# Kernel tuning notes

Measured on AMD Instinct MI355X. Metric: run time of the kernel, lower is better.

## Reference

```python
import jax, jax.numpy as jnp
from jax import lax

D_MODEL = 2048
BATCH = 2
SEQ = 16384
DEPTH = 2

GRID_W = 64
CTX_LEN = 256
HEAD_DIM = 128
HALF_DIM = HEAD_DIM // 2
AXIS_FREQS = HEAD_DIM // 4
ROPE_THETA = 10000.0
N_HEADS_A = 8
N_KV_A = 2
N_HEADS_B = 8
N_KV_B = 2
G_A = N_HEADS_A // N_KV_A
G_B = N_HEADS_B // N_KV_B
Q_BLOCK = 128
WINDOW = 128
BAND = Q_BLOCK + 2 * WINDOW
ATTN_SCALE = HEAD_DIM ** -0.5
NEG_INF = -1e30
Q_W = (N_HEADS_A + N_HEADS_B) * HEAD_DIM
KV_A_W = N_KV_A * HEAD_DIM
KV_B_W = N_KV_B * HEAD_DIM
KV_W = 2 * KV_A_W + 2 * KV_B_W
ATTN_WIDTH = Q_W
EVEN_IN = Q_W + KV_W + ATTN_WIDTH
POOL_WIDTH = D_MODEL
POOL_SIZES = (2, 4, 8, 16)
N_POOL_GROUPS = len(POOL_SIZES)
POOL_GROUP = POOL_WIDTH // N_POOL_GROUPS
ODD_IN = 2 * POOL_WIDTH
EPS = 1e-6
N_EVEN = (DEPTH + 1) // 2
N_ODD = DEPTH // 2


def _rmsnorm(x, g):
    xf = x.astype(jnp.float32)
    y = xf * lax.rsqrt(jnp.mean(xf * xf, axis=-1, keepdims=True) + EPS)
    return (y * g.astype(jnp.float32)).astype(x.dtype)


def _modulation(cvec, w, b):
    m = jax.nn.silu(cvec) @ w + b
    m = m[..., None, :]
    return m[..., :D_MODEL], m[..., D_MODEL:2 * D_MODEL], m[..., 2 * D_MODEL:]


def _axial_rope(rows):
    row = jnp.broadcast_to(jnp.arange(rows)[:, None], (rows, GRID_W)).reshape(-1).astype(jnp.float32)
    col = jnp.broadcast_to(jnp.arange(GRID_W)[None, :], (rows, GRID_W)).reshape(-1).astype(jnp.float32)
    inv = ROPE_THETA ** (-jnp.arange(AXIS_FREQS, dtype=jnp.float32) / AXIS_FREQS)
    ang = jnp.concatenate([row[:, None] * inv, col[:, None] * inv], axis=-1)
    return jnp.cos(ang), jnp.sin(ang)


def _rope(x, cos, sin):
    shape = (cos.shape[0],) + (1,) * (x.ndim - 3) + (cos.shape[1],)
    cos = cos.reshape(shape)
    sin = sin.reshape(shape)
    xf = x.astype(jnp.float32)
    x1, x2 = xf[..., :HALF_DIM], xf[..., HALF_DIM:]
    return jnp.concatenate([x1 * cos - x2 * sin, x2 * cos + x1 * sin], axis=-1).astype(x.dtype)


def _split_kv(kv):
    B, L = kv.shape[:2]
    kA = kv[..., :KV_A_W].reshape(B, L, N_KV_A, HEAD_DIM)
    vA = kv[..., KV_A_W:2 * KV_A_W].reshape(B, L, N_KV_A, HEAD_DIM)
    kB = kv[..., 2 * KV_A_W:2 * KV_A_W + KV_B_W].reshape(B, L, N_KV_B, HEAD_DIM)
    vB = kv[..., 2 * KV_A_W + KV_B_W:].reshape(B, L, N_KV_B, HEAD_DIM)
    return kA, vA, kB, vB


def _split_q(q):
    B, L = q.shape[:2]
    q = q.reshape(B, L, N_HEADS_A + N_HEADS_B, HEAD_DIM)
    qA = q[:, :, :N_HEADS_A].reshape(B, L, N_KV_A, G_A, HEAD_DIM)
    qB = q[:, :, N_HEADS_A:].reshape(B, L, N_KV_B, G_B, HEAD_DIM)
    return qA, qB


def _dense_attention(q, k, v):
    B, L = q.shape[:2]
    nb = L // Q_BLOCK

    def block(n):
        qb = lax.dynamic_slice_in_dim(q, n * Q_BLOCK, Q_BLOCK, axis=1)
        s = jnp.einsum('bqkgd,bskd->bkgqs', qb, k).astype(jnp.float32) * ATTN_SCALE
        p = jax.nn.softmax(s, axis=-1).astype(v.dtype)
        return jnp.einsum('bkgqs,bskd->bqkgd', p, v)

    o = lax.map(block, jnp.arange(nb))
    return jnp.moveaxis(o, 0, 1).reshape(B, L, -1)


def _window_attention(q, k, v, kc, vc, sink):
    B, L, KV, G, _ = q.shape
    C = kc.shape[1]
    nb = L // Q_BLOCK
    pad = ((0, 0), (WINDOW, WINDOW), (0, 0), (0, 0))
    kp = jnp.pad(k, pad)
    vp = jnp.pad(v, pad)
    sink_l = sink.astype(jnp.float32).reshape(1, KV, G, 1, 1)

    def block(n):
        start = n * Q_BLOCK
        qb = lax.dynamic_slice_in_dim(q, start, Q_BLOCK, axis=1)
        kb = lax.dynamic_slice_in_dim(kp, start, BAND, axis=1)
        vb = lax.dynamic_slice_in_dim(vp, start, BAND, axis=1)
        qpos = start + jnp.arange(Q_BLOCK)
        kpos = start - WINDOW + jnp.arange(BAND)
        valid = (jnp.abs(kpos[None, :] - qpos[:, None]) <= WINDOW) & (kpos >= 0)[None, :] & (kpos < L)[None, :]
        s_band = jnp.einsum('bqkgd,bjkd->bkgqj', qb, kb).astype(jnp.float32) * ATTN_SCALE
        s_band = jnp.where(valid, s_band, NEG_INF)
        s_ctx = jnp.einsum('bqkgd,bckd->bkgqc', qb, kc).astype(jnp.float32) * ATTN_SCALE
        s_sink = jnp.broadcast_to(sink_l, s_ctx.shape[:-1] + (1,))
        p = jax.nn.softmax(jnp.concatenate([s_band, s_ctx, s_sink], axis=-1), axis=-1).astype(v.dtype)
        return (jnp.einsum('bkgqj,bjkd->bqkgd', p[..., :BAND], vb)
                + jnp.einsum('bkgqc,bckd->bqkgd', p[..., BAND:BAND + C], vc))

    o = lax.map(block, jnp.arange(nb))
    return jnp.moveaxis(o, 0, 1).reshape(B, L, -1)


def _ctx_attention(q, k, v, sink=None):
    B, C = q.shape[:2]
    s = jnp.einsum('bqkgd,bckd->bkgqc', q, k).astype(jnp.float32) * ATTN_SCALE
    if sink is not None:
        KV, G = q.shape[2], q.shape[3]
        s_sink = jnp.broadcast_to(sink.astype(jnp.float32).reshape(1, KV, G, 1, 1), s.shape[:-1] + (1,))
        p = jax.nn.softmax(jnp.concatenate([s, s_sink], axis=-1), axis=-1)[..., :C]
    else:
        p = jax.nn.softmax(s, axis=-1)
    return jnp.einsum('bkgqc,bckd->bqkgd', p.astype(v.dtype), v).reshape(B, C, -1)


def _attention_layer(x, ctx, cos, sin, c, c_ctx, mod_w, mod_b, pre_g, post_g, w_in, q_norm, k_norm, sink, w_out, need_ctx_out):
    shift, scale, gate = _modulation(c, mod_w, mod_b)
    shift_c, scale_c, gate_c = _modulation(c_ctx, mod_w, mod_b)
    h = _rmsnorm(x, pre_g) * (1 + scale) + shift
    hc = _rmsnorm(ctx, pre_g) * (1 + scale_c) + shift_c

    proj = h @ w_in
    qA, qB = _split_q(proj[..., :Q_W])
    kA, vA, kB, vB = _split_kv(proj[..., Q_W:Q_W + KV_W])
    z = proj[..., Q_W + KV_W:]

    kA_c, vA_c, kB_c, vB_c = _split_kv(hc @ w_in[:, Q_W:Q_W + KV_W])
    kA_c = _rmsnorm(kA_c, k_norm)

    qA = _rope(_rmsnorm(qA, q_norm), cos, sin)
    kA = _rope(_rmsnorm(kA, k_norm), cos, sin)
    outA = _dense_attention(qA, jnp.concatenate([kA, kA_c], axis=1), jnp.concatenate([vA, vA_c], axis=1))

    outB = _window_attention(_rope(qB, cos, sin), _rope(kB, cos, sin), vB, kB_c, vB_c, sink)

    y = jnp.concatenate([outA, outB], axis=-1) * jax.nn.silu(z)
    x = x + gate * _rmsnorm(y @ w_out, post_g)

    if need_ctx_out:
        qA_c, qB_c = _split_q(hc @ w_in[:, :Q_W])
        z_c = hc @ w_in[:, Q_W + KV_W:]
        oA_c = _ctx_attention(_rmsnorm(qA_c, q_norm), kA_c, vA_c)
        oB_c = _ctx_attention(qB_c, kB_c, vB_c, sink)
        yc = jnp.concatenate([oA_c, oB_c], axis=-1) * jax.nn.silu(z_c)
        ctx = ctx + gate_c * _rmsnorm(yc @ w_out, post_g)
    return x, ctx


def _multiscale_pool(u, pool_w, pool_scale):
    B, L, _ = u.shape
    uf = u.astype(jnp.float32)
    cs = jnp.concatenate([jnp.zeros_like(uf[:, :1]), lax.cumsum(uf, axis=1)], axis=1)
    t = jnp.arange(L)
    outs = []
    for g, w in enumerate(POOL_SIZES):
        lo = jnp.clip(t - w // 2, 0, L)
        hi = jnp.clip(t + w // 2, 0, L)
        csg = cs[..., g * POOL_GROUP:(g + 1) * POOL_GROUP]
        mean = (jnp.take(csg, hi, axis=1) - jnp.take(csg, lo, axis=1)) / (hi - lo).astype(jnp.float32)[:, None]
        outs.append(mean - uf[..., g * POOL_GROUP:(g + 1) * POOL_GROUP])
    pooled = jnp.stack(outs, axis=2).astype(u.dtype)
    mixed = jnp.einsum('blgc,gcd->blgd', pooled, pool_w).reshape(B, L, POOL_WIDTH)
    return mixed * pool_scale


def _pool_layer(x, ctx, c, c_ctx, mod_w, mod_b, pre_g, post_g, w_in, pool_w, pool_scale, w_out, need_ctx_out):
    shift, scale, gate = _modulation(c, mod_w, mod_b)
    h = _rmsnorm(x, pre_g) * (1 + scale) + shift
    proj = h @ w_in
    y = _multiscale_pool(proj[..., :POOL_WIDTH], pool_w, pool_scale) * jax.nn.silu(proj[..., POOL_WIDTH:])
    x = x + gate * _rmsnorm(y @ w_out, post_g)
    if need_ctx_out:
        shift_c, scale_c, gate_c = _modulation(c_ctx, mod_w, mod_b)
        hc = _rmsnorm(ctx, pre_g) * (1 + scale_c) + shift_c
        pc = hc @ w_in
        yc = _multiscale_pool(pc[..., :POOL_WIDTH], pool_w, pool_scale) * jax.nn.silu(pc[..., POOL_WIDTH:])
        ctx = ctx + gate_c * _rmsnorm(yc @ w_out, post_g)
    return x, ctx


def setup_inputs(seed: int = 0) -> dict:
    key = jax.random.key(seed)
    ks = jax.random.split(key, 24)
    f32 = jnp.float32

    def nrm(k, shape, s):
        return jax.random.normal(k, shape, f32) * s

    return {
        'x': nrm(ks[0], (BATCH, SEQ, D_MODEL), 1.0),
        'c': nrm(ks[1], (BATCH, D_MODEL), 1.0),
        'ctx': nrm(ks[2], (BATCH, CTX_LEN, D_MODEL), 1.0),
        'c_ctx': nrm(ks[3], (D_MODEL,), 1.0),
        'ev_mod_w': nrm(ks[4], (N_EVEN, D_MODEL, 3 * D_MODEL), 0.5 * D_MODEL ** -0.5),
        'ev_mod_b': nrm(ks[5], (N_EVEN, 3 * D_MODEL), 0.02),
        'ev_pre_g': 1.0 + nrm(ks[6], (N_EVEN, D_MODEL), 0.05),
        'ev_post_g': 1.0 + nrm(ks[7], (N_EVEN, D_MODEL), 0.05),
        'ev_w_in': nrm(ks[8], (N_EVEN, D_MODEL, EVEN_IN), D_MODEL ** -0.5),
        'ev_q_norm': 1.0 + nrm(ks[9], (N_EVEN, HEAD_DIM), 0.05),
        'ev_k_norm': 1.0 + nrm(ks[10], (N_EVEN, HEAD_DIM), 0.05),
        'ev_sink': nrm(ks[11], (N_EVEN, N_HEADS_B), 0.5),
# ... rest of the reference not shown
```

## Files before the change

### kernel.hip

```cpp
#include <hip/hip_runtime.h>
#include <hip/hip_cooperative_groups.h>
#include <cstdio>
#include <cstdint>
#include <cmath>
namespace cg = cooperative_groups;

#define LAS __attribute__((address_space(3)))
typedef unsigned short bf16_t;
typedef short bf16x8 __attribute__((ext_vector_type(8)));
typedef short s16x4 __attribute__((ext_vector_type(4)));
typedef float f32x4 __attribute__((ext_vector_type(4)));
typedef float f32x16 __attribute__((ext_vector_type(16)));
typedef unsigned u32x4 __attribute__((ext_vector_type(4)));
typedef unsigned u32x2 __attribute__((ext_vector_type(2)));

__device__ __forceinline__ unsigned cvt_pk_bf16(float lo, float hi) { unsigned r; asm volatile("v_cvt_pk_bf16_f32 %0, %1, %2" : "=v"(r) : "v"(lo), "v"(hi)); return r; }
__device__ __forceinline__ float bf_lo(unsigned w) { return __uint_as_float(w << 16); }
__device__ __forceinline__ float bf_hi(unsigned w) { return __uint_as_float(w & 0xffff0000u); }
__device__ __forceinline__ float bf2f(bf16_t h) { return __uint_as_float(((unsigned)h) << 16); }
__device__ __forceinline__ float silu_f(float v) { return v * __builtin_amdgcn_rcpf(1.f + __builtin_amdgcn_exp2f(-v * 1.4426950408889634f)); }

constexpr int DM = 2048, NB = 2, SEQ = 16384, CTX = 256, HD = 128;
constexpr int MLAT = NB * SEQ;
constexpr int MALL = MLAT + NB * CTX;
// ... 99 lines not shown
    } else {
        PG8_STAGE(PG8_SB(0, 0), cB, voffB); PG8_STAGE(PG8_SA(0, 0), cA, voffA); PG8_STAGE(PG8_SB(0, 1), cB + hstepB, voffB); PG8_STAGE(PG8_SA(0, 1), cA + hstepA, voffA);
        if (wr == 1) PG8_BAR;
        PG8_WAIT_V(4); PG8_BAR;
        PG8_STAGE(PG8_SB(1, 0), cB + kstep, voffB); PG8_STAGE(PG8_SA(1, 0), cA + kstep, voffA); PG8_STAGE(PG8_SB(1, 1), cB + hstepB + kstep, voffB);
        PG8_WAIT_V(6); PG8_BAR;
    }
    for (;;) {
        const bool has_next = S.next(ui + 1, nxt);
        const char* nA = has_next ? (const char*)g.A + (size_t)nxt.pm * tstepA + (size_t)(nxt.pn / g.gdiv) * (size_t)K * 2 : cA; const char* nB = has_next ? (const char*)g.Bt + (size_t)nxt.pn * tstepB : cB;
        for (int t = 0; t < nt; t += 2) {
            const bool last = (t == nt - 2);
            const char* a1 = cA + (size_t)(t + 1) * kstep;
            const char* a2 = last ? nA : cA + (size_t)(t + 2) * kstep; const char* b2 = last ? nB : cB + (size_t)(t + 2) * kstep;
            const char* a3 = a2 + kstep; const char* b3 = b2 + kstep;
            if (last && has_next) S.a_ready(nxt);
            if constexpr (SP2) {
            PG8_LDB(B0, 0, 0); PG8_LDB(B1, 0, 1); PG8_SCHED; PG8_LDA(At, 0, 0); PG8_STAGE(PG8_SA(1, 1), a1 + hstepA, voffA);
            PG8_WAIT_V(8); PG8_WAIT_L(0); PG8_BAR; PG8_MMA(0, 0, At, B0); PG8_MMA(0, 1, At, B1); PG8_BAR; PG8_SCHED;
            PG8_LDA(At, 0, 1); PG8_STAGE(PG8_SB(0, 0), b2, voffB); PG8_STAGE(PG8_SB(0, 1), b2 + hstepB, voffB); PG8_STAGE(PG8_SA(0, 0), a2, voffA);
            PG8_WAIT_V(8); PG8_WAIT_L(0); PG8_BAR; PG8_MMA(1, 0, At, B0); PG8_MMA(1, 1, At, B1); PG8_BAR; PG8_SCHED;
            PG8_LDB(B0, 1, 0); PG8_LDB(B1, 1, 1); PG8_SCHED; PG8_LDA(At, 1, 0); PG8_STAGE(PG8_SA(0, 1), a2 + hstepA, voffA);
            PG8_WAIT_V(8); PG8_WAIT_L(0); PG8_BAR; PG8_MMA(0, 0, At, B0); PG8_MMA(0, 1, At, B1); PG8_BAR; PG8_SCHED;
            PG8_LDA(At, 1, 1); PG8_STAGE(PG8_SB(1, 0), b3, voffB); PG8_STAGE(PG8_SB(1, 1), b3 + hstepB, voffB); PG8_STAGE(PG8_SA(1, 0), a3, voffA);
            PG8_WAIT_V(8); PG8_WAIT_L(0); PG8_BAR; PG8_MMA(1, 0, At, B0); PG8_MMA(1, 1, At, B1); PG8_BAR; PG8_SCHED;
            } else {
            PG8_LDB(B0, 0, 0); PG8_SCHED; PG8_LDA(At, 0, 0); PG8_STAGE(PG8_SA(1, 1), a1 + hstepA, voffA);
            PG8_WAIT_L(8); PG8_BAR; PG8_WAIT_L(0); PG8_MMA(0, 0, At, B0); PG8_BAR; PG8_SCHED;
            PG8_LDB(B1, 0, 1); PG8_STAGE(PG8_SB(0, 0), b2, voffB);
            PG8_BAR; PG8_WAIT_L(0); PG8_MMA(0, 1, At, B1); PG8_BAR;
            PG8_LDA(At, 0, 1); PG8_STAGE(PG8_SA(0, 0), a2, voffA);
            PG8_BAR; PG8_WAIT_L(0); PG8_MMA(1, 0, At, B0); PG8_BAR; PG8_SCHED;
            PG8_STAGE(PG8_SB(0, 1), b2 + hstepB, voffB);
            PG8_WAIT_V(6); PG8_BAR; PG8_MMA(1, 1, At, B1); PG8_BAR;
            PG8_LDB(B0, 1, 0); PG8_SCHED; PG8_LDA(At, 1, 0); PG8_STAGE(PG8_SA(0, 1), a2 + hstepA, voffA);
            PG8_WAIT_L(8); PG8_BAR; PG8_WAIT_L(0); PG8_MMA(0, 0, At, B0); PG8_BAR; PG8_SCHED;
            PG8_LDB(B1, 1, 1); PG8_STAGE(PG8_SB(1, 0), b3, voffB);
            PG8_BAR; PG8_WAIT_L(0); PG8_MMA(0, 1, At, B1); PG8_BAR;
            PG8_LDA(At, 1, 1); PG8_STAGE(PG8_SA(1, 0), a3, voffA);
            PG8_BAR; PG8_WAIT_L(0); PG8_MMA(1, 0, At, B0); PG8_BAR; PG8_SCHED;
            PG8_STAGE(PG8_SB(1, 1), b3 + hstepB, voffB);
            PG8_WAIT_V(6); PG8_BAR; PG8_MMA(1, 1, At, B1); PG8_BAR;
            }
        }
        if constexpr (ALIGN_EPI) { if (wr == 0) PG8_BAR; }
        if constexpr (!Epi::AFTER_DRAIN) { E(acc, cur, wr, wc, fr, fq); S.done(cur); }
        if (!has_next) break;
#pragma unroll
        for (int a = 0; a < 2; ++a)
#pragma unroll
            for (int b = 0; b < 2; ++b)
#pragma unroll
                for (int m = 0; m < 4; ++m)
#pragma unroll
                    for (int n = 0; n < 2; ++n) acc[a][b][m][n] = (f32x4){0.f, 0.f, 0.f, 0.f};
        cur = nxt; cA = nA; cB = nB; ++ui;
        if constexpr (ALIGN_EPI) { if (wr == 1) PG8_BAR; }
    }
    PG8_WAIT_V(0);
    if constexpr (!ALIGN_EPI) { if (wr == 0) PG8_BAR; }
    PG8_BAR;
    if constexpr (Epi::AFTER_DRAIN) { E.fused(acc, cur, wr, wc, fr, fq, lds, wid, lane); S.done(cur); }
#undef PG8_SA
#undef PG8_SB
#undef PG8_STAGE
#undef PG8_LDA
#undef PG8_LDB
#undef PG8_MMA
#undef PG8_WAIT_V
#undef PG8_WAIT_L
#undef PG8_BAR
#undef PG8_SCHED
}
}

namespace att {
constexpr int D = 128, NW = 8, QBLK = 32, KVBLK = 64, LDP = EVEN_IN;
constexpr float SCALE = 0.088388347648318440f, THR = 8.f;
constexpr size_t SHM_V = KVBLK * D * 2, SHM_K = KVBLK * D * 2, SHM_ATTN = 2 * SHM_V + 2 * SHM_K + NW * 64 * 4;
#define KSWZ(row, colB) ((row) * 256 + ((colB) ^ (((row) & 7) << 4)))
#define SBAR() __builtin_amdgcn_sched_barrier(0)
__device__ __forceinline__ int crow(int r, int hi) { return (r & 3) + 8 * (r >> 2) + 4 * hi; }

__device__ __forceinline__ void partialSM(f32x16& p0, f32x16& p1, float& m_reg, float& mn, float& alpha) {
  constexpr float C = SCALE * 1.4426950408889634f;
  float pmax = p0[0];
#pragma unroll
  for (int r = 1; r < 16; ++r) pmax = fmaxf(pmax, p0[r]);
#pragma unroll
  for (int r = 0; r < 16; ++r) pmax = fmaxf(pmax, p1[r]);
  { auto rr = __builtin_amdgcn_permlane32_swap(__float_as_uint(pmax), __float_as_uint(pmax), false, false);
    pmax = fmaxf(__uint_as_float(rr[0]), __uint_as_float(rr[1])); }
  if (__builtin_expect(__all(pmax - m_reg <= THR / SCALE), 1)) { mn = m_reg; alpha = 1.f; }
  else { mn = fmaxf(m_reg, pmax); alpha = __builtin_amdgcn_exp2f((m_reg - mn) * C); m_reg = mn; }
  float mnC = -mn * C;
#pragma unroll
  for (int r = 0; r < 16; ++r) p0[r] = fmaf(p0[r], C, mnC);
#pragma unroll
  for (int r = 0; r < 16; ++r) p1[r] = fmaf(p1[r], C, mnC);
#pragma unroll
  for (int r = 0; r < 16; ++r) p0[r] = __builtin_amdgcn_exp2f(p0[r]);
}
__device__ __forceinline__ void finishSM(f32x16& p0, f32x16& p1, float alpha, float& l_reg, bf16x8& pa0, bf16x8& pa1, bf16x8& pa2, bf16x8& pa3) {
#pragma unroll
  for (int r = 0; r < 16; ++r) p1[r] = __builtin_amdgcn_exp2f(p1[r]);
  float ps = 0;
#pragma unroll
  for (int r = 0; r < 16; ++r) ps += p0[r];
#pragma unroll
  for (int r = 0; r < 16; ++r) ps += p1[r];
  { auto rr = __builtin_amdgcn_permlane32_swap(__float_as_uint(ps), __float_as_uint(ps), false, false);
    ps = __uint_as_float(rr[0]) + __uint_as_float(rr[1]); }
  l_reg = l_reg * alpha + ps;
#define PK4(P, BASE, OUT) do { unsigned a0 = cvt_pk_bf16(P[BASE + 0], P[BASE + 1]), a1 = cvt_pk_bf16(P[BASE + 2], P[BASE + 3]);   \
    unsigned b0 = cvt_pk_bf16(P[BASE + 4], P[BASE + 5]), b1 = cvt_pk_bf16(P[BASE + 6], P[BASE + 7]);                              \
    auto r0 = __builtin_amdgcn_permlane32_swap(a0, b0, false, false); auto r1 = __builtin_amdgcn_permlane32_swap(a1, b1, false, false); \
    u32x4 w = {r0[0], r1[0], r0[1], r1[1]}; OUT = *reinterpret_cast<bf16x8*>(&w); } while (0)
  PK4(p0, 0, pa0); PK4(p0, 8, pa1); PK4(p1, 0, pa2); PK4(p1, 8, pa3);
#undef PK4
}
__device__ __forceinline__ void qkt(f32x16& p0, f32x16& p1, const bf16_t* Ks, const bf16x8* qr, int r32, int hi) {
  p0 = f32x16{}; p1 = f32x16{};
#pragma unroll
  for (int d0 = 0; d0 < 8; ++d0) { int cb = (d0 * 16 + hi * 8) * 2;
    bf16x8 b0 = *reinterpret_cast<const bf16x8*>((const char*)Ks + KSWZ(r32, cb));
    bf16x8 b1 = *reinterpret_cast<const bf16x8*>((const char*)Ks + KSWZ(32 + r32, cb));
    p0 = __builtin_amdgcn_mfma_f32_32x32x16_bf16(b0, qr[d0], p0, 0, 0, 0);
    p1 = __builtin_amdgcn_mfma_f32_32x32x16_bf16(b1, qr[d0], p1, 0, 0, 0); }
}
__device__ __forceinline__ int v_st(int k, int c) { const int kk = (k & ~0xC) | ((k & 4) << 1) | ((k & 8) >> 1); return ((kk >> 3) * 4 + (c >> 5)) * 512 + ((kk & 7) * 32 + (c & 31)) * 2; }
__device__ __forceinline__ int v_rd_base(int lane) { return ((lane & 3) << 3) | (((lane >> 2) & 3) << 6) | (((lane >> 4) & 1) << 5) | (((lane >> 5) & 1) << 8); }
constexpr int v_rd_off(int d0, int ks, int half) { return d0 * 512 + ks * 4096 + half * 2048; }
template <int OFF> __device__ __forceinline__ s16x4 tr_read(int vb) {
  s16x4 r; asm volatile("ds_read_b64_tr_b16 %0, %1 offset:%2" : "=&v"(r) : "v"(vb), "i"(OFF) : "memory"); return r;
}
template <int D0> __device__ __forceinline__ void pv_one(f32x16& od, int vb, bf16x8 pa0, bf16x8 pa1, bf16x8 pa2, bf16x8 pa3) {
  const s16x4 l0 = tr_read<v_rd_off(D0, 0, 0)>(vb), h0 = tr_read<v_rd_off(D0, 0, 1)>(vb), l1 = tr_read<v_rd_off(D0, 1, 0)>(vb), h1 = tr_read<v_rd_off(D0, 1, 1)>(vb);
  const s16x4 l2 = tr_read<v_rd_off(D0, 2, 0)>(vb), h2 = tr_read<v_rd_off(D0, 2, 1)>(vb), l3 = tr_read<v_rd_off(D0, 3, 0)>(vb), h3 = tr_read<v_rd_off(D0, 3, 1)>(vb);
  asm volatile("s_waitcnt lgkmcnt(0)" ::: "memory"); SBAR();
#define PK(L, H) (bf16x8){L[0], L[1], L[2], L[3], H[0], H[1], H[2], H[3]}
  od = __builtin_amdgcn_mfma_f32_32x32x16_bf16(pa0, PK(l0, h0), od, 0, 0, 0);
  od = __builtin_amdgcn_mfma_f32_32x32x16_bf16(pa1, PK(l1, h1), od, 0, 0, 0);
  od = __builtin_amdgcn_mfma_f32_32x32x16_bf16(pa2, PK(l2, h2), od, 0, 0, 0);
  od = __builtin_amdgcn_mfma_f32_32x32x16_bf16(pa3, PK(l3, h3), od, 0, 0, 0);
#undef PK
}
__device__ __forceinline__ void pv_d0(f32x16* o, int vb, bf16x8 pa0, bf16x8 pa1, bf16x8 pa2, bf16x8 pa3) {
  pv_one<0>(o[0], vb, pa0, pa1, pa2, pa3); pv_one<1>(o[1], vb, pa0, pa1, pa2, pa3); pv_one<2>(o[2], vb, pa0, pa1, pa2, pa3); pv_one<3>(o[3], vb, pa0, pa1, pa2, pa3);
}

template <bool WIN>
__device__ __forceinline__ void attn_unit(const bf16_t* __restrict__ Qb, const bf16_t* __restrict__ Kc, const bf16_t* __restrict__ Vc, const bf16_t* __restrict__ Zb,
                                          bf16_t* __restrict__ Yb, long lat0, long ctx0, int q0, float sinkv, char* lds) {
  const int tid = threadIdx.x, wid = tid >> 6, lane = tid & 63, r32 = lane & 31, hi = lane >> 5;
  bf16_t* V_lds = (bf16_t*)lds; bf16_t* K_lds = (bf16_t*)(lds + 2 * SHM_V);
  float* ws = (float*)(lds + 2 * SHM_V + 2 * SHM_K) + wid * 64; float* li_l = ws; float* al_l = ws + 32;
  float m_reg = -1e30f, l_reg = 0; f32x16 o[4] = {}; bf16x8 qr[8];
  const bf16_t* Qw = Qb + (long)(wid * QBLK + r32) * LDP + hi * 8;
#pragma unroll
  for (int d0 = 0; d0 < 8; ++d0) qr[d0] = *reinterpret_cast<const bf16x8*>(Qw + d0 * 16);
  const int sr = tid >> 4, sc = (tid & 15) * 8, vst0 = v_st(sr, sc), vst1 = v_st(32 + sr, sc);
  const int vb0 = (int)(uintptr_t)V_lds + v_rd_base(lane);
  const int tb0 = WIN ? ((q0 / 64 - 2) > 0 ? (q0 / 64 - 2) : 0) : 0;
  const int tb1 = WIN ? ((q0 / 64 + 5) < 255 ? (q0 / 64 + 5) : 255) : 0;
  const int NT = WIN ? (4 + tb1 - tb0 + 1) : (SEQ / KVBLK + CTX / KVBLK);
#define TROW(t) (WIN ? ((t) < 4 ? ctx0 + 64 * (t) : lat0 + 64 * (long)(tb0 + (t) - 4)) : ((t) < SEQ / KVBLK ? lat0 + 64 * (long)(t) : ctx0 + 64 * (long)((t) - SEQ / KVBLK)))
  struct { bf16x8 vs0, vs1, ks0, ks1; } sr_[2];
  const int ldo0 = sr * LDP + sc, ldo1 = (32 + sr) * LDP + sc;
#define SLOAD(i, t) do { const long R_ = TROW(t); const bf16_t* vt_ = Vc + R_ * LDP; const bf16_t* kt_ = Kc + R_ * LDP; \
    sr_[i].vs0 = *reinterpret_cast<const bf16x8*>(vt_ + ldo0); sr_[i].vs1 = *reinterpret_cast<const bf16x8*>(vt_ + ldo1); \
    sr_[i].ks0 = *reinterpret_cast<const bf16x8*>(kt_ + ldo0); sr_[i].ks1 = *reinterpret_cast<const bf16x8*>(kt_ + ldo1); } while (0)
#define SWRITE(b, i) do { *(bf16x8*)((char*)V_lds + (b) * SHM_V + vst0) = sr_[i].vs0;          \
    *(bf16x8*)((char*)V_lds + (b) * SHM_V + vst1) = sr_[i].vs1; int kc = sc * 2;               \
    *(bf16x8*)((char*)K_lds + (b) * SHM_K + KSWZ(sr, kc)) = sr_[i].ks0;                       \
    *(bf16x8*)((char*)K_lds + (b) * SHM_K + KSWZ(32 + sr, kc)) = sr_[i].ks1; } while (0)
#define SWAIT() asm volatile("s_waitcnt vmcnt(4)" ::: "memory")
#define RESC(a) do { if (__any((a) < 1.f)) { if (hi == 0) al_l[r32] = (a); asm volatile("s_waitcnt lgkmcnt(0)" ::: "memory"); \
    _Pragma("unroll") for (int d = 0; d < 4; ++d) _Pragma("unroll") for (int r = 0; r < 16; ++r) o[d][r] *= al_l[crow(r, hi)]; } } while (0)
#define MASKT(P0, P1, t) do { if (WIN && (t) >= 4) { const int dk_ = 64 * (tb0 + (t) - 4) - (q0 + wid * QBLK + r32); \
    _Pragma("unroll") for (int r = 0; r < 16; ++r) { const int d_ = dk_ + crow(r, hi); \
      if (d_ > 128 || d_ < -128) P0[r] = -1e30f; if (d_ + 32 > 128 || d_ + 32 < -128) P1[r] = -1e30f; } } } while (0)
  f32x16 pA0, pA1, pB0, pB1; float mnA, mnB, alA, alB; bf16x8 pa0, pa1, pa2, pa3;
  constexpr int SE = 0, SO = 1;
  SLOAD(SE, 0); asm volatile("s_waitcnt vmcnt(0)" ::: "memory"); SWRITE(0, SE); __syncthreads();
  qkt(pA0, pA1, K_lds, qr, r32, hi); MASKT(pA0, pA1, 0); partialSM(pA0, pA1, m_reg, mnA, alA);
  SLOAD(SO, 1); if (2 < NT) SLOAD(SE, 2);
  SWAIT(); SWRITE(1, SO); __syncthreads();
  for (int j = 1; j + 1 < NT; j += 2) {
    SBAR(); qkt(pB0, pB1, (bf16_t*)((char*)K_lds + SHM_K), qr, r32, hi);
    finishSM(pA0, pA1, alA, l_reg, pa0, pa1, pa2, pa3); SBAR();
    SLOAD(SO, j + 2); SBAR();
    pv_d0(o, vb0, pa0, pa1, pa2, pa3); MASKT(pB0, pB1, j); partialSM(pB0, pB1, m_reg, mnB, alB);
    __syncthreads(); SWAIT(); SWRITE(0, SE);
    RESC(alB); __syncthreads();
    SBAR(); qkt(pA0, pA1, K_lds, qr, r32, hi);
    finishSM(pB0, pB1, alB, l_reg, pa0, pa1, pa2, pa3); SBAR();
    if (j + 3 < NT) SLOAD(SE, j + 3); SBAR();
    pv_d0(o, vb0 + (int)SHM_V, pa0, pa1, pa2, pa3); MASKT(pA0, pA1, j + 1); partialSM(pA0, pA1, m_reg, mnA, alA);
    __syncthreads(); SWAIT(); SWRITE(1, SO);
    RESC(alA); __syncthreads();
  }
  SBAR(); qkt(pB0, pB1, (bf16_t*)((char*)K_lds + SHM_K), qr, r32, hi);
  finishSM(pA0, pA1, alA, l_reg, pa0, pa1, pa2, pa3); SBAR();
  pv_d0(o, vb0, pa0, pa1, pa2, pa3); MASKT(pB0, pB1, NT - 1); partialSM(pB0, pB1, m_reg, mnB, alB);
  __syncthreads(); RESC(alB);
  finishSM(pB0, pB1, alB, l_reg, pa0, pa1, pa2, pa3); SBAR();
  pv_d0(o, vb0 + (int)SHM_V, pa0, pa1, pa2, pa3);
  if (WIN) l_reg += __builtin_amdgcn_exp2f(sinkv * 1.4426950408889634f - m_reg * (SCALE * 1.4426950408889634f));
  if (hi == 0) li_l[r32] = l_reg; asm volatile("s_waitcnt lgkmcnt(0)" ::: "memory");
  float rli[16];
#pragma unroll
  for (int r = 0; r < 16; ++r) rli[r] = __builtin_amdgcn_rcpf(li_l[4 * hi + (r & 3) + 8 * (r >> 2)]);
  __syncthreads();
  { bf16_t* stg = (bf16_t*)lds + wid * (QBLK * D); bf16_t* sp = stg + (4 * hi) * D + r32;
#pragma unroll
    for (int r = 0; r < 16; ++r) {
#pragma unroll
      for (int d0 = 0; d0 < 4; ++d0) { const float y = o[d0][r] * rli[r]; sp[((r & 3) + 8 * (r >> 2)) * D + d0 * 32] = (bf16_t)(cvt_pk_bf16(y, y) & 0xffffu); } }
    asm volatile("s_waitcnt lgkmcnt(0)" ::: "memory");
    const int row0 = lane >> 4, ch = (lane & 15) * 8;
    const bf16_t* Zw = Zb + (long)(wid * QBLK + row0) * LDP + ch; bf16_t* Yw = Yb + (long)(wid * QBLK + row0) * DM + ch; const bf16_t* sq = stg + row0 * D + ch;
#pragma unroll
    for (int i = 0; i < 8; ++i) {
      const u32x4 v = *(const u32x4*)(sq + i * 4 * D); const u32x4 z = *(const u32x4*)(Zw + (long)i * 4 * LDP);
      u32x4 w; w.x = cvt_pk_bf16(bf_lo(v.x) * bf_lo(z.x), bf_hi(v.x) * bf_hi(z.x)); w.y = cvt_pk_bf16(bf_lo(v.y) * bf_lo(z.y), bf_hi(v.y) * bf_hi(z.y));
      w.z = cvt_pk_bf16(bf_lo(v.z) * bf_lo(z.z), bf_hi(v.z) * bf_hi(z.z)); w.w = cvt_pk_bf16(bf_lo(v.w) * bf_lo(z.w), bf_hi(v.w) * bf_hi(z.w));
      *(u32x4*)(Yw + (long)i * 4 * DM) = w; } }
  __syncthreads();
#undef TROW
#undef SLOAD
#undef SWRITE
#undef SWAIT
#undef RESC
#undef MASKT
}
}

constexpr size_t MiB = 1u << 20;
constexpr size_t WS_MODP = 0;
constexpr size_t WS_MOD = 8 * MiB;
constexpr size_t WS_ROPE = 9 * MiB;
constexpr size_t WS_BAR = 9 * MiB + 512 * 1024;
constexpr size_t WS_W0IN = 10 * MiB;
constexpr size_t WS_W0OUT = 30 * MiB;
constexpr size_t WS_W1IN = 38 * MiB;
constexpr size_t WS_WPOOL = 54 * MiB;
constexpr size_t WS_W1OUT = 56 * MiB;
constexpr size_t WS_H = 64 * MiB;
constexpr size_t WS_P = 196 * MiB;
constexpr size_t WS_Y = 524 * MiB;
constexpr size_t WS_T = 652 * MiB;
constexpr size_t WS_END = 780 * MiB;
constexpr int LDS_BYTES = 147456, MISC_OFF = 131072 + 320;
#ifndef ATT_SEL
#define ATT_SEL 3
#endif

#define XB_TMO      128
#define XB_XCNT(j)  (256  + 64 * (j))
#define XB_XSUB(j)  (1280 + 64 * (j))
#define XB_XGEN(j)  (2304 + 64 * (j))
#define XB_TOP      3328
#define XB_TOPGEN   3392
#define XCD_BAR_WORDS 3456
#define XB_SPIN_CAP (1u << 18)

__device__ __forceinline__ unsigned xb_ld(unsigned* p)              { return __hip_atomic_load(p, __ATOMIC_RELAXED, __HIP_MEMORY_SCOPE_AGENT); }
__device__ __forceinline__ unsigned xb_add(unsigned* p, unsigned v) { return __hip_atomic_fetch_add(p, v, __ATOMIC_RELAXED, __HIP_MEMORY_SCOPE_AGENT); }
__device__ __forceinline__ unsigned xb_xcc_id() { return (unsigned)__builtin_amdgcn_s_getreg((3 << 11) | 20) & 0xFu; }
#define XB_SPIN(cond, bar) do { unsigned _sp = 0; while (cond) { __builtin_amdgcn_s_sleep(1); \
    if ((++_sp & 255u) == 0u) { if (xb_ld(&(bar)[XB_TMO])) break; if (_sp > XB_SPIN_CAP) { atomicAdd(&(bar)[XB_TMO], 1u); break; } } } } while (0)

struct XcdBarrier {
    unsigned* bar; unsigned x;
    volatile LAS unsigned* st;
};

__device__ __forceinline__ XcdBarrier xcd_barrier_post(unsigned* bar, volatile LAS unsigned* st) {
    XcdBarrier b; b.bar = bar; b.x = xb_xcc_id(); b.st = st;
    if (threadIdx.x == 0) (void)xb_add(&bar[XB_XCNT(b.x)], 1u);
    return b;
}
__device__ __forceinline__ void xcd_barrier_complete(unsigned* bar, unsigned x, unsigned& nloc, unsigned& nx) {
    const unsigned G = gridDim.x * gridDim.y * gridDim.z;
    unsigned sum, cnt, mine, sp = 0u;
    for (;;) {
        sum = 0u; cnt = 0u; mine = 0u;
#pragma unroll
        for (unsigned j = 0; j < 16; ++j) { const unsigned c = xb_ld(&bar[XB_XCNT(j)]); sum += c; cnt += (c > 0u) ? 1u : 0u; mine = (j == x) ? c : mine; }
        if (sum == G) break;
        __builtin_amdgcn_s_sleep(1);
        if ((++sp & 255u) == 0u) { if (xb_ld(&bar[XB_TMO])) break; if (sp > XB_SPIN_CAP) { atomicAdd(&bar[XB_TMO], 1u); break; } }
    }
    nloc = mine > 0u ? mine : 1u; nx = cnt > 0u ? cnt : 1u;
}

__device__ __forceinline__ void xcd_barrier(const XcdBarrier& b) {
    asm volatile("s_waitcnt vmcnt(0)" ::: "memory");
    __syncthreads();
    if (threadIdx.x == 0) {
        unsigned* bar = b.bar;
        __builtin_amdgcn_s_waitcnt(0);
        unsigned nloc = b.st[0], nx = b.st[1];
        if (nloc == 0u) { xcd_barrier_complete(bar, b.x, nloc, nx); b.st[0] = nloc; b.st[1] = nx; }
        const unsigned old = xb_add(&bar[XB_XSUB(b.x)], 1u);
        const unsigned gen = old / nloc;
        if (old + 1u == (gen + 1u) * nloc) {
            __builtin_amdgcn_fence(__ATOMIC_RELEASE, "agent");
            asm volatile("s_waitcnt vmcnt(0)" ::: "memory");
            const unsigned og = xb_add(&bar[XB_TOP], 1u);
// ... 78 lines not shown
    for (int i = 0; i < 2 * H; ++i) { S[0] += bf_lo(w[i].x); S[1] += bf_hi(w[i].x); S[2] += bf_lo(w[i].y); S[3] += bf_hi(w[i].y); S[4] += bf_lo(w[i].z); S[5] += bf_hi(w[i].z); S[6] += bf_lo(w[i].w); S[7] += bf_hi(w[i].w); }
#pragma unroll
    for (int r = 0; r < 8; ++r) { const int t = t0 + r; const int tlo = (t - H) > 0 ? (t - H) : 0, thi = (t + H) < SEQ ? (t + H) : SEQ; const float inv = 1.0f / (float)(thi - tlo);
        const u32x4 ow = w[r + H];
        u32x4 o; o.x = cvt_pk_bf16(S[0] * inv - bf_lo(ow.x), S[1] * inv - bf_hi(ow.x)); o.y = cvt_pk_bf16(S[2] * inv - bf_lo(ow.y), S[3] * inv - bf_hi(ow.y));
        o.z = cvt_pk_bf16(S[4] * inv - bf_lo(ow.z), S[5] * inv - bf_hi(ow.z)); o.w = cvt_pk_bf16(S[6] * inv - bf_lo(ow.w), S[7] * inv - bf_hi(ow.w));
        *(u32x4*)(Hp + (base + t) * DM + cg8) = o;
        if (r < 7) { const u32x4 a = w[r + 2 * H], d = w[r];
            S[0] += bf_lo(a.x) - bf_lo(d.x); S[1] += bf_hi(a.x) - bf_hi(d.x); S[2] += bf_lo(a.y) - bf_lo(d.y); S[3] += bf_hi(a.y) - bf_hi(d.y);
            S[4] += bf_lo(a.z) - bf_lo(d.z); S[5] += bf_hi(a.z) - bf_hi(d.z); S[6] += bf_lo(a.w) - bf_lo(d.w); S[7] += bf_hi(a.w) - bf_hi(d.w); } }
}

__global__ void __launch_bounds__(512, 2) mk_fwd(Args args) {
    extern __shared__ __attribute__((aligned(16))) unsigned char lds[];
    cg::grid_group grid = cg::this_grid();
    const int tid = threadIdx.x, lane = tid & 63, wave = __builtin_amdgcn_readfirstlane(tid >> 6);
    const int G = gridDim.x, bx = blockIdx.x;
    const int vcu = (G % 8 == 0) ? (bx % 8) * (G / 8) + bx / 8 : bx;
    const int gw = vcu * 8 + wave, NGW = G * 8;
    unsigned char* ws = args.ws;
    const float* x = args.in[0]; const float* cvec = args.in[1]; const float* ctx = args.in[2]; const float* c_ctx = args.in[3];
    float* modp = (float*)(ws + WS_MODP); float* mod = (float*)(ws + WS_MOD);
    float* rowtab = (float*)(ws + WS_ROPE); float* coltab = rowtab + 256 * 32 * 2;
    bf16_t* W0in = (bf16_t*)(ws + WS_W0IN); bf16_t* W0out = (bf16_t*)(ws + WS_W0OUT); bf16_t* W1in = (bf16_t*)(ws + WS_W1IN);
    bf16_t* Wpool = (bf16_t*)(ws + WS_WPOOL); bf16_t* W1out = (bf16_t*)(ws + WS_W1OUT);
    bf16_t* Hb = (bf16_t*)(ws + WS_H); bf16_t* Pb = (bf16_t*)(ws + WS_P); bf16_t* Yb = (bf16_t*)(ws + WS_Y); bf16_t* Tb = (bf16_t*)(ws + WS_T);
    float* out = args.out;
    const int lo = args.ph_lo, hi = args.ph_hi;
    volatile LAS unsigned* MISC = (volatile LAS unsigned*)((LAS unsigned char*)lds + MISC_OFF);
    if (tid < 32) MISC[tid] = 0u;
    __syncthreads();
    if (lo < 0) { __threadfence(); grid.sync(); __threadfence(); }
    XcdBarrier bar = xcd_barrier_post((unsigned*)(ws + WS_BAR), MISC + 8);
#ifndef MK_MASK
#define MK_MASK 0x1fff
#endif
#define IN(k) (((MK_MASK >> (k)) & 1) && lo <= (k) && (k) < hi)
#ifndef MK_DUP
#define MK_DUP 0
#endif
#define REP(k) for (int rep_ = 0; rep_ < (((MK_DUP >> (k)) & 1) ? 2 : 1); ++rep_)
#define SEAM(k) do { if (IN(k) && IN((k) + 1)) xcd_barrier(bar); } while (0)

    if (IN(0)) REP(0) {
        {
            LAS float* sl = (LAS float*)lds;
            for (int i = tid; i < 3 * DM; i += 512) { const float v = i < 2 * DM ? cvec[i] : c_ctx[i - 2 * DM]; sl[i] = silu_f(v); }
            __syncthreads();
            for (int it = bx; it < 2 * 12 * 32; it += G) {
                const int l = it / 384, cb = (it % 384) / 32, kc = it % 32; const float* W = args.in[l ? 13 : 4]; const int j = cb * 512 + tid;
                float s0 = 0.f, s1 = 0.f, s2 = 0.f;
#pragma unroll 8
                for (int k = kc * 64; k < kc * 64 + 64; ++k) { const float w = W[(size_t)k * (3 * DM) + j]; s0 += sl[k] * w; s1 += sl[DM + k] * w; s2 += sl[2 * DM + k] * w; }
                float* pp = modp + ((size_t)(l * 32 + kc) * 3) * (3 * DM) + j; pp[0] = s0; pp[3 * DM] = s1; pp[2 * 3 * DM] = s2;
            }
            __syncthreads();
        }
        {
            LAS float* scr = (LAS float*)(lds + wave * 16384);
            constexpr int I0 = (DM / 64) * (EVEN_IN / 32), I1 = (DM / 64) * (DM / 32), I2 = (DM / 64) * (ODD_IN / 32), I3 = 4 * (512 / 64) * (512 / 32), I4 = I1;
            for (int it = gw; it < I0 + I1 + I2 + I3 + I4; it += NGW) {
                int r = it;
                if (r < I0) { transpose_item(args.in[8], DM, EVEN_IN, W0in, 0, scr, r, lane); continue; } r -= I0;
                if (r < I1) { transpose_item(args.in[12], DM, DM, W0out, 0, scr, r, lane); continue; } r -= I1;
                if (r < I2) { transpose_item(args.in[17], DM, ODD_IN, W1in, 0, scr, r, lane); continue; } r -= I2;
                if (r < I3) { const int g = r / 128; transpose_item(args.in[18] + (size_t)g * 512 * 512, 512, 512, Wpool, g * 512, scr, r % 128, lane); continue; } r -= I3;
                transpose_item(args.in[20], DM, DM, W1out, 0, scr, r, lane);
            }
        }
        if (bx == 0 && tid < 32) {
            const double c1 = args.cs1[tid], s1 = args.sn1[tid]; double c = 1.0, s = 0.0;
            for (int n = 0; n < 256; ++n) { rowtab[(n * 32 + tid) * 2] = (float)c; rowtab[(n * 32 + tid) * 2 + 1] = (float)s;
                if (n < 64) { coltab[(n * 32 + tid) * 2] = (float)c; coltab[(n * 32 + tid) * 2 + 1] = (float)s; }
                const double cn = c * c1 - s * s1, sn = s * c1 + c * s1; c = cn; s = sn; }
        }
    }
    SEAM(0);
    if (IN(1)) {
        for (int i = bx * 512 + tid; i < 2 * 3 * 3 * DM; i += G * 512) {
            const int l = i / (9 * DM), v = (i / (3 * DM)) % 3, j = i % (3 * DM); float s = args.in[l ? 14 : 5][j];
            for (int kc = 0; kc < 32; ++kc) s += modp[((size_t)(l * 32 + kc) * 3 + v) * (3 * DM) + j];
            mod[i] = s;
        }
    }
    SEAM(1);
    if (IN(2)) REP(2) {
        for (int m = gw; m < MALL; m += NGW) {
            const float* xr; int v;
            if (m < MLAT) { xr = x + (size_t)m * DM; v = m / SEQ; } else { xr = ctx + (size_t)(m - MLAT) * DM; v = 2; }
            const float* mv = mod + (size_t)v * 3 * DM;
            prenorm_row(xr, args.in[6], mv, mv + DM, Hb + (size_t)m * DM, lane);
        }
    }
    SEAM(2);
    if (IN(3)) REP(3) {
        pg8::Gemm g{Hb, W0in, MALL, EVEN_IN, DM, DM, DM, 1 << 20}; pg8::StaticOrder S; S.init(MALL, EVEN_IN, G, bx);
        pg8::EpiMk E{Pb, EVEN_IN, COL_Z, nullptr, nullptr, 0};
        pg8::gemm_phase<pg8::EpiMk, pg8::StaticOrder, true, true>((LAS unsigned char*)lds, g, S, E);
    }
    SEAM(3);
    if (IN(4)) {
        const float* qn = args.in[9]; const float* kn = args.in[10];
        const int sub = lane & 15, e0 = sub * 8, i0 = (sub & 7) * 8, hq = lane >> 4; const bool upper = sub >= 8;
        float gq[8], gk[8];
#pragma unroll
        for (int e = 0; e < 8; ++e) { gq[e] = qn[e0 + e]; gk[e] = kn[e0 + e]; }
        for (int m = gw; m < MALL; m += NGW) {
            const bool isctx = m >= MLAT;
            bf16_t* prow_ = Pb + (size_t)m * EVEN_IN + hq * HD + e0;
            u32x4 w[6];
#pragma unroll
            for (int hg = 0; hg < 6; ++hg) w[hg] = *(const u32x4*)(prow_ + hg * 4 * HD);
            const int t = m & (SEQ - 1); const int prow = t >> 6, pcol = t & 63;
            const float* tab = (i0 < 32) ? (rowtab + (prow * 32 + i0) * 2) : (coltab + (pcol * 32 + (i0 - 32)) * 2);
            f32x4 tb[4];
#pragma unroll
            for (int q = 0; q < 4; ++q) tb[q] = *(const f32x4*)(tab + 4 * q);
#pragma unroll
            for (int hg = 0; hg < 6; ++hg) {
                const int hd = hg * 4 + hq;
                const bool is_qa = hg < 2, is_ka = (hg == 4 && hq < 2), is_v = (hg >= 4 && hq >= 2);
                const bool do_norm = is_qa || is_ka, do_rope = !is_v && !isctx;
                float v[8] = {bf_lo(w[hg].x), bf_hi(w[hg].x), bf_lo(w[hg].y), bf_hi(w[hg].y), bf_lo(w[hg].z), bf_hi(w[hg].z), bf_lo(w[hg].w), bf_hi(w[hg].w)};
                if (hg < 2 || hg == 4) {
                    float ss = 0.f;
#pragma unroll
                    for (int e = 0; e < 8; ++e) ss += v[e] * v[e];
                    ss += __shfl_xor(ss, 1); ss += __shfl_xor(ss, 2); ss += __shfl_xor(ss, 4); ss += __shfl_xor(ss, 8);
                    if (do_norm) { const float rstd = 1.0f / sqrtf(ss * (1.f / HD) + EPS);
#pragma unroll
                        for (int e = 0; e < 8; ++e) v[e] = v[e] * rstd * (is_qa ? gq[e] : gk[e]); }
                }
                float r[8];
#pragma unroll
                for (int e = 0; e < 8; ++e) { const float oth = __shfl_xor(v[e], 8); float cs = 1.f, sn = 0.f; if (do_rope) { cs = tb[e >> 1][(e & 1) * 2]; sn = tb[e >> 1][(e & 1) * 2 + 1]; }
                    r[e] = upper ? (v[e] * cs + oth * sn) : (v[e] * cs - oth * sn); }
                (void)hd;
                if (!is_v && (!isctx || is_ka)) { u32x4 o; o.x = cvt_pk_bf16(r[0], r[1]); o.y = cvt_pk_bf16(r[2], r[3]); o.z = cvt_pk_bf16(r[4], r[5]); o.w = cvt_pk_bf16(r[6], r[7]); *(u32x4*)(prow_ + hg * 4 * HD) = o; }
            }
        }
    }
    SEAM(4);
    if (IN(5)) REP(5) {
        const float* sink = args.in[11];
#define ATT_UNIT_SETUP const int uu = u & 1023; const int combo = (uu & 255) >> 6, qb = uu & 63, gq = uu >> 8;   \
            const int b = combo >> 1, kv = combo & 1; const long lat0 = (long)b * SEQ, ctx0 = (long)MLAT + (long)b * CTX; const int q0 = qb * 256; \
            const bf16_t* Qp = Pb + (size_t)(lat0 + q0) * EVEN_IN + COL_Q + head * HD; const bf16_t* Zp = Pb + (size_t)(lat0 + q0) * EVEN_IN + COL_Z + head * HD; \
            bf16_t* Yp = Yb + (size_t)(lat0 + q0) * DM + head * HD;
        if (ATT_SEL & 1) for (int u = vcu; u < 1024; u += G) {
            const int head = (((u & 255) >> 6) & 1) * 4 + (u >> 8);
            ATT_UNIT_SETUP
            att::attn_unit<false>(Qp, Pb + COL_KA + kv * HD, Pb + COL_VA + kv * HD, Zp, Yp, lat0, ctx0, q0, 0.f, (char*)lds);
        }
        if (ATT_SEL & 2) {
            unsigned* ctr = (unsigned*)(args.ws + WS_BAR) + 3584;
            for (;;) {
                __syncthreads();
                if (tid == 0) MISC[16] = __hip_atomic_fetch_add(ctr, 1u, __ATOMIC_RELAXED, __HIP_MEMORY_SCOPE_AGENT);
                __syncthreads();
                const int ub = (int)MISC[16];
                if (ub >= 1024) break;
                const int u = 1024 + ub;
                const int head = 8 + (((u & 255) >> 6) & 1) * 4 + ((u & 1023) >> 8);
                ATT_UNIT_SETUP
                att::attn_unit<true>(Qp, Pb + COL_KB + kv * HD, Pb + COL_VB + kv * HD, Zp, Yp, lat0, ctx0, q0, sink[kv * 4 + gq], (char*)lds);
            }
        }
#undef ATT_UNIT_SETUP
    }
    SEAM(5);
    if (IN(6)) REP(6) {
        pg8::Gemm g{Yb, W0out, MLAT, DM, DM, DM, DM, 1 << 20}; pg8::StaticOrder S; S.init(MLAT, DM, G, bx);
        pg8::EpiMk E{Tb, DM, 1 << 30, nullptr, nullptr, 0};
        pg8::gemm_phase<pg8::EpiMk, pg8::StaticOrder, true, true>((LAS unsigned char*)lds, g, S, E);
    }
    SEAM(6);
    if (IN(7)) REP(7) {
        for (int m = gw; m < MLAT; m += NGW) {
            const int b = m / SEQ; const float* m0 = mod + (size_t)b * 3 * DM; const float* m1 = mod + (size_t)(3 + b) * 3 * DM;
            postnorm_row<true>(Tb + (size_t)m * DM, x + (size_t)m * DM, args.in[7], m0 + 2 * DM, out + (size_t)m * DM, args.in[15], m1, m1 + DM, Hb + (size_t)m * DM, lane);
        }
    }
    SEAM(7);
    if (IN(8)) REP(8) {
        pg8::Gemm g{Hb, W1in, MLAT, ODD_IN, DM, DM, DM, 1 << 20}; pg8::StaticOrder S; S.init(MLAT, ODD_IN, G, bx);
        pg8::EpiMk E{Pb, ODD_IN, DM, nullptr, nullptr, 0};
        pg8::gemm_phase<pg8::EpiMk, pg8::StaticOrder, true, true>((LAS unsigned char*)lds, g, S, E);
    }
    SEAM(8);
    if (IN(9)) REP(9) {
        const int cg8 = (tid & 255) * 8, g = __builtin_amdgcn_readfirstlane(cg8 >> 9);
        for (int ch = bx; ch < MLAT / 16; ch += G) {
            const int m0 = ch * 16 + (tid >> 8) * 8, t0 = m0 & (SEQ - 1); const size_t base = (size_t)(m0 - t0);
            if (g == 0) pool_chunk<1>(Pb, Hb, base, t0, cg8); else if (g == 1) pool_chunk<2>(Pb, Hb, base, t0, cg8);
            else if (g == 2) pool_chunk<4>(Pb, Hb, base, t0, cg8); else pool_chunk<8>(Pb, Hb, base, t0, cg8);
        }
    }
    SEAM(9);
    if (IN(10)) REP(10) {
        pg8::Gemm g{Hb, Wpool, MLAT, DM, 512, DM, 512, 2}; pg8::StaticOrder S; S.init(MLAT, DM, G, bx);
        pg8::EpiMk E{Yb, DM, 1 << 30, args.in[19], Pb + DM, ODD_IN};
        pg8::gemm_phase<pg8::EpiMk, pg8::StaticOrder, true, true>((LAS unsigned char*)lds, g, S, E);
    }
    SEAM(10);
    if (IN(11)) REP(11) {
        pg8::Gemm g{Yb, W1out, MLAT, DM, DM, DM, DM, 1 << 20}; pg8::StaticOrder S; S.init(MLAT, DM, G, bx);
        pg8::EpiMk E{Tb, DM, 1 << 30, nullptr, nullptr, 0};
        pg8::gemm_phase<pg8::EpiMk, pg8::StaticOrder, true, true>((LAS unsigned char*)lds, g, S, E);
    }
    SEAM(11);
    if (IN(12)) {
        for (int m = gw; m < MLAT; m += NGW) {
            const int b = m / SEQ; const float* m1 = mod + (size_t)(3 + b) * 3 * DM;
            postnorm_row<false>(Tb + (size_t)m * DM, out + (size_t)m * DM, args.in[16], m1 + 2 * DM, out + (size_t)m * DM, nullptr, nullptr, nullptr, nullptr, lane);
        }
    }
#ifdef MK_XSYNC
    for (int i = 0; i < MK_XSYNC; ++i) xcd_barrier(bar);
#endif
#undef IN
#undef SEAM
}

constexpr int N_PHASES = 13;
#ifndef MK_PER_PHASE
#define MK_PER_PHASE 0
#endif
extern "C" void kernel_launch(void* const* d_in, const int* in_sizes, int n_in, void* d_out, int out_size, void* d_ws, size_t ws_size, hipStream_t stream) {
    static int grid = 0;
    if (grid == 0) {
        if (n_in != 21 || out_size != MLAT * DM || ws_size < WS_END) { fprintf(stderr, "kernel_launch: unexpected shapes (n_in %d out %d ws %zu)\n", n_in, out_size, ws_size); grid = -1; return; }
        int dev = 0, cus = 0, per_cu = 0;
        hipGetDevice(&dev); hipDeviceGetAttribute(&cus, hipDeviceAttributeMultiprocessorCount, dev);
        if (hipFuncSetAttribute((const void*)mk_fwd, hipFuncAttributeMaxDynamicSharedMemorySize, LDS_BYTES) != hipSuccess) { fprintf(stderr, "kernel_launch: hipFuncSetAttribute failed\n"); grid = -1; return; }
        if (hipOccupancyMaxActiveBlocksPerMultiprocessor(&per_cu, (const void*)mk_fwd, 512, LDS_BYTES) != hipSuccess || per_cu < 1) per_cu = 1;
        (void)hipGetLastError();
        grid = cus * per_cu;
    }
    if (grid < 0) return;
    (void)hipMemsetAsync((char*)d_ws + WS_BAR, 0, 4096 * 4, stream);
    Args a{};
    for (int i = 0; i < 21; ++i) a.in[i] = (const float*)d_in[i];
    a.out = (float*)d_out; a.ws = (unsigned char*)d_ws;
    for (int f = 0; f < 32; ++f) { const double inv = pow(10000.0, -(double)f / 32.0); a.cs1[f] = cos(inv); a.sn1[f] = sin(inv); }
#if MK_PER_PHASE
    for (int p = 0; p < N_PHASES; ++p) { a.ph_lo = p; a.ph_hi = p + 1; hipLaunchKernelGGL(mk_fwd, dim3(grid), dim3(512), LDS_BYTES, stream, a); }
#else
    a.ph_lo = 0; a.ph_hi = N_PHASES;
// ... 6 lines not shown
```

Baseline: 4.935 ms.

## Skip online-softmax max tracking for dense attention when q/k norms bound logits

Computes a bound on attention logits from the max absolute q/k RMSNorm gains (RMS-normalised vectors have bounded norm). When the bound is small enough, it folds the softmax scale and log2e into the q norm gain and lets the dense-attention path skip the running-max reduction, rescaling and FMA, exponentiating raw scores directly. This removes per-tile max and shuffle work and the output rescale in the hot loop. It also changes the Q/Z/Y addressing to 32-bit offsets. The bound check is exact math, but it relies on the norm gains keeping exp2 in float range, and the sink/windowed path is left unchanged.

New measurement: 4.706 ms (median of 2 runs). 1.05x faster.

```diff
diff --git a/kernel.hip b/kernel.hip
--- a/kernel.hip
+++ b/kernel.hip
@@ -205,8 +205,12 @@
 #define SBAR() __builtin_amdgcn_sched_barrier(0)
 __device__ __forceinline__ int crow(int r, int hi) { return (r & 3) + 8 * (r >> 2) + 4 * hi; }
 
-__device__ __forceinline__ void partialSM(f32x16& p0, f32x16& p1, float& m_reg, float& mn, float& alpha) {
+__device__ __forceinline__ void partialSM(f32x16& p0, f32x16& p1, float& m_reg, float& mn, float& alpha, bool nomax) {
   constexpr float C = SCALE * 1.4426950408889634f;
+  if (nomax) { alpha = 1.f; mn = 0.f;
+#pragma unroll
+    for (int r = 0; r < 16; ++r) p0[r] = __builtin_amdgcn_exp2f(p0[r]);
+    return; }
   float pmax = p0[0];
 #pragma unroll
   for (int r = 1; r < 16; ++r) pmax = fmaxf(pmax, p0[r]);
@@ -274,14 +278,14 @@
 
 template <bool WIN>
 __device__ __forceinline__ void attn_unit(const bf16_t* __restrict__ Qb, const bf16_t* __restrict__ Kc, const bf16_t* __restrict__ Vc, const bf16_t* __restrict__ Zb,
-                                          bf16_t* __restrict__ Yb, long lat0, long ctx0, int q0, float sinkv, char* lds) {
+                                          bf16_t* __restrict__ Yb, long lat0, long ctx0, int q0, float sinkv, bool nomax, char* lds) {
   const int tid = threadIdx.x, wid = tid >> 6, lane = tid & 63, r32 = lane & 31, hi = lane >> 5;
   bf16_t* V_lds = (bf16_t*)lds; bf16_t* K_lds = (bf16_t*)(lds + 2 * SHM_V);
   float* ws = (float*)(lds + 2 * SHM_V + 2 * SHM_K) + wid * 64; float* li_l = ws; float* al_l = ws + 32;
   float m_reg = -1e30f, l_reg = 0; f32x16 o[4] = {}; bf16x8 qr[8];
-  const bf16_t* Qw = Qb + (long)(wid * QBLK + r32) * LDP + hi * 8;
-#pragma unroll
-  for (int d0 = 0; d0 < 8; ++d0) qr[d0] = *reinterpret_cast<const bf16x8*>(Qw + d0 * 16);
+  const int qoff = (wid * QBLK + r32) * LDP + hi * 8;
+#pragma unroll
+  for (int d0 = 0; d0 < 8; ++d0) qr[d0] = *reinterpret_cast<const bf16x8*>(Qb + qoff + d0 * 16);
   const int sr = tid >> 4, sc = (tid & 15) * 8, vst0 = v_st(sr, sc), vst1 = v_st(32 + sr, sc);
   const int vb0 = (int)(uintptr_t)V_lds + v_rd_base(lane);
   const int tb0 = WIN ? ((q0 / 64 - 2) > 0 ? (q0 / 64 - 2) : 0) : 0;
@@ -306,26 +310,26 @@
   f32x16 pA0, pA1, pB0, pB1; float mnA, mnB, alA, alB; bf16x8 pa0, pa1, pa2, pa3;
   constexpr int SE = 0, SO = 1;
   SLOAD(SE, 0); asm volatile("s_waitcnt vmcnt(0)" ::: "memory"); SWRITE(0, SE); __syncthreads();
-  qkt(pA0, pA1, K_lds, qr, r32, hi); MASKT(pA0, pA1, 0); partialSM(pA0, pA1, m_reg, mnA, alA);
+  qkt(pA0, pA1, K_lds, qr, r32, hi); MASKT(pA0, pA1, 0); partialSM(pA0, pA1, m_reg, mnA, alA, nomax);
   SLOAD(SO, 1); if (2 < NT) SLOAD(SE, 2);
   SWAIT(); SWRITE(1, SO); __syncthreads();
   for (int j = 1; j + 1 < NT; j += 2) {
     SBAR(); qkt(pB0, pB1, (bf16_t*)((char*)K_lds + SHM_K), qr, r32, hi);
     finishSM(pA0, pA1, alA, l_reg, pa0, pa1, pa2, pa3); SBAR();
     SLOAD(SO, j + 2); SBAR();
-    pv_d0(o, vb0, pa0, pa1, pa2, pa3); MASKT(pB0, pB1, j); partialSM(pB0, pB1, m_reg, mnB, alB);
+    pv_d0(o, vb0, pa0, pa1, pa2, pa3); MASKT(pB0, pB1, j); partialSM(pB0, pB1, m_reg, mnB, alB, nomax);
     __syncthreads(); SWAIT(); SWRITE(0, SE);
     RESC(alB); __syncthreads();
     SBAR(); qkt(pA0, pA1, K_lds, qr, r32, hi);
     finishSM(pB0, pB1, alB, l_reg, pa0, pa1, pa2, pa3); SBAR();
     if (j + 3 < NT) SLOAD(SE, j + 3); SBAR();
-    pv_d0(o, vb0 + (int)SHM_V, pa0, pa1, pa2, pa3); MASKT(pA0, pA1, j + 1); partialSM(pA0, pA1, m_reg, mnA, alA);
+    pv_d0(o, vb0 + (int)SHM_V, pa0, pa1, pa2, pa3); MASKT(pA0, pA1, j + 1); partialSM(pA0, pA1, m_reg, mnA, alA, nomax);
     __syncthreads(); SWAIT(); SWRITE(1, SO);
     RESC(alA); __syncthreads();
   }
   SBAR(); qkt(pB0, pB1, (bf16_t*)((char*)K_lds + SHM_K), qr, r32, hi);
   finishSM(pA0, pA1, alA, l_reg, pa0, pa1, pa2, pa3); SBAR();
-  pv_d0(o, vb0, pa0, pa1, pa2, pa3); MASKT(pB0, pB1, NT - 1); partialSM(pB0, pB1, m_reg, mnB, alB);
+  pv_d0(o, vb0, pa0, pa1, pa2, pa3); MASKT(pB0, pB1, NT - 1); partialSM(pB0, pB1, m_reg, mnB, alB, nomax);
   __syncthreads(); RESC(alB);
   finishSM(pB0, pB1, alB, l_reg, pa0, pa1, pa2, pa3); SBAR();
   pv_d0(o, vb0 + (int)SHM_V, pa0, pa1, pa2, pa3);
@@ -342,13 +346,13 @@
       for (int d0 = 0; d0 < 4; ++d0) { const float y = o[d0][r] * rli[r]; sp[((r & 3) + 8 * (r >> 2)) * D + d0 * 32] = (bf16_t)(cvt_pk_bf16(y, y) & 0xffffu); } }
     asm volatile("s_waitcnt lgkmcnt(0)" ::: "memory");
     const int row0 = lane >> 4, ch = (lane & 15) * 8;
-    const bf16_t* Zw = Zb + (long)(wid * QBLK + row0) * LDP + ch; bf16_t* Yw = Yb + (long)(wid * QBLK + row0) * DM + ch; const bf16_t* sq = stg + row0 * D + ch;
+    const int zoff = (wid * QBLK + row0) * LDP + ch, yoff = (wid * QBLK + row0) * DM + ch; const bf16_t* sq = stg + row0 * D + ch;
 #pragma unroll
     for (int i = 0; i < 8; ++i) {
-      const u32x4 v = *(const u32x4*)(sq + i * 4 * D); const u32x4 z = *(const u32x4*)(Zw + (long)i * 4 * LDP);
+      const u32x4 v = *(const u32x4*)(sq + i * 4 * D); const u32x4 z = *(const u32x4*)(Zb + zoff + i * 4 * LDP);
       u32x4 w; w.x = cvt_pk_bf16(bf_lo(v.x) * bf_lo(z.x), bf_hi(v.x) * bf_hi(z.x)); w.y = cvt_pk_bf16(bf_lo(v.y) * bf_lo(z.y), bf_hi(v.y) * bf_hi(z.y));
       w.z = cvt_pk_bf16(bf_lo(v.z) * bf_lo(z.z), bf_hi(v.z) * bf_hi(z.z)); w.w = cvt_pk_bf16(bf_lo(v.w) * bf_lo(z.w), bf_hi(v.w) * bf_hi(z.w));
-      *(u32x4*)(Yw + (long)i * 4 * DM) = w; } }
+      *(u32x4*)(Yb + yoff + i * 4 * DM) = w; } }
   __syncthreads();
 #undef TROW
 #undef SLOAD
@@ -593,6 +597,13 @@
             for (int kc = 0; kc < 32; ++kc) s += modp[((size_t)(l * 32 + kc) * 3 + v) * (3 * DM) + j];
             mod[i] = s;
         }
+        if (bx == 0 && tid < 64) {
+            float gq = fmaxf(fabsf(args.in[9][tid]), fabsf(args.in[9][tid + 64])), gk = fmaxf(fabsf(args.in[10][tid]), fabsf(args.in[10][tid + 64]));
+#pragma unroll
+            for (int o_ = 1; o_ < 64; o_ <<= 1) { gq = fmaxf(gq, __shfl_xor(gq, o_)); gk = fmaxf(gk, __shfl_xor(gk, o_)); }
+            const float bound_log2 = 11.3137085f * 1.4426950408889634f * 1.02f * gq * gk;
+            if (tid == 0) mod[2 * 3 * 3 * DM] = (bound_log2 <= 60.f) ? 1.f : 0.f;
+        }
     }
     SEAM(1);
     if (IN(2)) REP(2) {
@@ -613,9 +624,10 @@
     if (IN(4)) {
         const float* qn = args.in[9]; const float* kn = args.in[10];
         const int sub = lane & 15, e0 = sub * 8, i0 = (sub & 7) * 8, hq = lane >> 4; const bool upper = sub >= 8;
+        const float qsc = (mod[2 * 3 * 3 * DM] != 0.f) ? (0.088388347648318440f * 1.4426950408889634f) : 1.f;
         float gq[8], gk[8];
 #pragma unroll
-        for (int e = 0; e < 8; ++e) { gq[e] = qn[e0 + e]; gk[e] = kn[e0 + e]; }
+        for (int e = 0; e < 8; ++e) { gq[e] = qn[e0 + e] * qsc; gk[e] = kn[e0 + e]; }
         for (int m = gw; m < MALL; m += NGW) {
             const bool isctx = m >= MLAT;
             bf16_t* prow_ = Pb + (size_t)m * EVEN_IN + hq * HD + e0;
@@ -653,7 +665,7 @@
     }
     SEAM(4);
     if (IN(5)) REP(5) {
-        const float* sink = args.in[11];
+        const float* sink = args.in[11]; const bool fastA = __builtin_amdgcn_readfirstlane(mod[2 * 3 * 3 * DM] != 0.f ? 1 : 0) != 0;
 #define ATT_UNIT_SETUP const int uu = u & 1023; const int combo = (uu & 255) >> 6, qb = uu & 63, gq = uu >> 8;   \
             const int b = combo >> 1, kv = combo & 1; const long lat0 = (long)b * SEQ, ctx0 = (long)MLAT + (long)b * CTX; const int q0 = qb * 256; \
             const bf16_t* Qp = Pb + (size_t)(lat0 + q0) * EVEN_IN + COL_Q + head * HD; const bf16_t* Zp = Pb + (size_t)(lat0 + q0) * EVEN_IN + COL_Z + head * HD; \
@@ -661,7 +673,7 @@
         if (ATT_SEL & 1) for (int u = vcu; u < 1024; u += G) {
             const int head = (((u & 255) >> 6) & 1) * 4 + (u >> 8);
             ATT_UNIT_SETUP
-            att::attn_unit<false>(Qp, Pb + COL_KA + kv * HD, Pb + COL_VA + kv * HD, Zp, Yp, lat0, ctx0, q0, 0.f, (char*)lds);
+            att::attn_unit<false>(Qp, Pb + COL_KA + kv * HD, Pb + COL_VA + kv * HD, Zp, Yp, lat0, ctx0, q0, 0.f, fastA, (char*)lds);
         }
         if (ATT_SEL & 2) {
             unsigned* ctr = (unsigned*)(args.ws + WS_BAR) + 3584;
@@ -674,7 +686,7 @@
                 const int u = 1024 + ub;
                 const int head = 8 + (((u & 255) >> 6) & 1) * 4 + ((u & 1023) >> 8);
                 ATT_UNIT_SETUP
-                att::attn_unit<true>(Qp, Pb + COL_KB + kv * HD, Pb + COL_VB + kv * HD, Zp, Yp, lat0, ctx0, q0, sink[kv * 4 + gq], (char*)lds);
+                att::attn_unit<true>(Qp, Pb + COL_KB + kv * HD, Pb + COL_VB + kv * HD, Zp, Yp, lat0, ctx0, q0, sink[kv * 4 + gq], false, (char*)lds);
             }
         }
 #undef ATT_UNIT_SETUP
```
